# Optimization experiments

Measured on AMD Instinct MI355X. Metric: run time of the kernel, lower is better.

Reference implementation:

```python
import jax, jax.numpy as jnp
from jax import lax

D_MODEL = 1024
BATCH = 16
SEQ = 2048
DEPTH = 2

GRID_W = 64
CTX_LEN = 256
ROPE_THETA = 10000.0
NORM_EPS = 1e-6
NEG = -1e30

BRANCH_WIDTH = D_MODEL // 2
N_BRANCH = 3

A_HEAD = 64
A_HEADS = BRANCH_WIDTH // A_HEAD
A_DECAY_LORA = 64
A_ICLR_LORA = 64
A_GN_EPS = 64e-5
A_SHIFT_COLS = 3 * BRANCH_WIDTH + 2 * A_DECAY_LORA + 2 * A_ICLR_LORA

B_HEADS = 8
B_NOPE = 64
B_ROPE = 32
B_QK = B_NOPE + B_ROPE
B_V = BRANCH_WIDTH // B_HEADS
B_Q_LORA = 256
B_KV_LORA = 128
B_PROJ_COLS = B_Q_LORA + B_KV_LORA + B_ROPE
Q_BLOCK = 128

C_HEAD = 64
C_HEADS = BRANCH_WIDTH // C_HEAD
C_KV_HEADS = 2
C_GROUP = C_HEADS // C_KV_HEADS
C_KV_WIDTH = C_KV_HEADS * C_HEAD
C_PROJ_COLS = BRANCH_WIDTH + 2 * C_KV_WIDTH
WINDOW = 128
W_BLOCK = 128

IN_CUTS = (
    A_SHIFT_COLS,
    A_SHIFT_COLS + BRANCH_WIDTH,
    A_SHIFT_COLS + BRANCH_WIDTH + B_PROJ_COLS,
    A_SHIFT_COLS + 2 * BRANCH_WIDTH + B_PROJ_COLS,
    A_SHIFT_COLS + 2 * BRANCH_WIDTH + B_PROJ_COLS + C_PROJ_COLS,
    A_SHIFT_COLS + 3 * BRANCH_WIDTH + B_PROJ_COLS + C_PROJ_COLS,
)
N_IN = IN_CUTS[-1] + N_BRANCH * D_MODEL


def rms_norm(x, gain, eps=NORM_EPS):
    xf = x.astype(jnp.float32)
    y = xf * lax.rsqrt(jnp.mean(xf * xf, axis=-1, keepdims=True) + eps)
    return (y * gain.astype(jnp.float32)).astype(x.dtype)


def axial_rope_tables(n_tokens, rot_dim):
    rows = n_tokens // GRID_W
    row = jnp.repeat(jnp.arange(rows), GRID_W).astype(jnp.float32)
    col = jnp.tile(jnp.arange(GRID_W), rows).astype(jnp.float32)
    axis_dim = rot_dim // 2
    inv = ROPE_THETA ** (-(2.0 * jnp.arange(axis_dim // 2, dtype=jnp.float32)) / axis_dim)
    ang = jnp.concatenate([row[:, None] * inv, col[:, None] * inv], axis=-1)
    return jnp.cos(ang), jnp.sin(ang)


def apply_axial_rope(x, cos, sin):
    a = x.shape[-1] // 2
    q = a // 2
    c = cos[:, None, :].astype(x.dtype)
    s = sin[:, None, :].astype(x.dtype)

    def rot(xa, ca, sa):
        x1, x2 = xa[..., :q], xa[..., q:]
        return jnp.concatenate([x1 * ca - x2 * sa, x1 * sa + x2 * ca], axis=-1)

    return jnp.concatenate([rot(x[..., :a], c[..., :q], s[..., :q]),
                            rot(x[..., a:], c[..., q:], s[..., q:])], axis=-1)


def token_shift(z, mu_prev, mu_next):
    prev = jnp.pad(z[:, :-1], ((0, 0), (1, 0), (0, 0)))
    nxt = jnp.pad(z[:, 1:], ((0, 0), (0, 1), (0, 0)))
    return z + mu_prev * (prev - z) + mu_next * (nxt - z)


def rwkv7_prepare(z, mu_prev, mu_next, w0, w_up, a0, a_up, k_k, k_a):
    B, T, _ = z.shape
    z = token_shift(z, mu_prev, mu_next).astype(jnp.float32)
    r, k, v, wd, ad = jnp.split(
        z, [BRANCH_WIDTH, 2 * BRANCH_WIDTH, 3 * BRANCH_WIDTH, 3 * BRANCH_WIDTH + 2 * A_DECAY_LORA], axis=-1)
    wd = wd.reshape(B, T, 2, A_DECAY_LORA)
    ad = ad.reshape(B, T, 2, A_ICLR_LORA)
    w_log = -jax.nn.softplus(-(w0 + jnp.einsum('btdr,drc->btdc', jnp.tanh(wd), w_up))) - 0.5
    decay = jnp.exp(-jnp.exp(w_log))
    a = jax.nn.sigmoid(a0 + jnp.einsum('btdr,drc->btdc', ad, a_up))
    kk = (k * k_k).reshape(B, T, A_HEADS, A_HEAD)
    kk = kk * lax.rsqrt(jnp.maximum(jnp.sum(kk * kk, axis=-1, keepdims=True), 1e-24))
    k_dir = k[:, :, None, :] * (1.0 + (a - 1.0) * k_a)
    heads = lambda t: t.reshape(B, T, 2, A_HEADS, A_HEAD)
    return (r.reshape(B, T, A_HEADS, A_HEAD), v.reshape(B, T, A_HEADS, A_HEAD), kk,
            heads(decay), heads(k_dir), heads(a))


def rwkv7_scan(r, decay, k, v, kk, a, s0, reverse):
    def step(S, inp):
        r_t, w_t, k_t, v_t, kk_t, a_t = inp
        sa = jnp.einsum('bhvk,bhk->bhv', S, kk_t)
        S = (S * w_t[:, :, None, :] - sa[..., None] * (kk_t * a_t)[:, :, None, :]
             + v_t[..., None] * k_t[:, :, None, :])
        return S, jnp.einsum('bhvk,bhk->bhv', S, r_t)

    xs = tuple(jnp.swapaxes(t, 0, 1) for t in (r, decay, k, v, kk, a))
    s_final, ys = lax.scan(step, s0, xs, reverse=reverse)
    return s_final, jnp.swapaxes(ys, 0, 1)


def rwkv7_readout(y, r, v, k_dir, r_k, gn_g, gn_b, dtype):
    B, T = y.shape[:2]
    mu = jnp.mean(y, axis=-1, keepdims=True)
    var = jnp.mean(jnp.square(y - mu), axis=-1, keepdims=True)
    yn = ((y - mu) * lax.rsqrt(var + A_GN_EPS)).reshape(B, T, BRANCH_WIDTH) * gn_g + gn_b
    bonus = jnp.sum(r[:, :, None] * k_dir * r_k, axis=-1, keepdims=True) * v[:, :, None]
    return (yn + jnp.sum(bonus, axis=2).reshape(B, T, BRANCH_WIDTH)).astype(dtype)


def rwkv7_branch(za, zac, mu_prev, mu_next, w0, w_up, a0, a_up, k_k, k_a, r_k, gn_g, gn_b, ctx_out):
    lat = rwkv7_prepare(za, mu_prev, mu_next, w0, w_up, a0, a_up, k_k, k_a)
    cx = rwkv7_prepare(zac, mu_prev, mu_next, w0, w_up, a0, a_up, k_k, k_a)
    B = za.shape[0]
    s0 = jnp.zeros((B, A_HEADS, A_HEAD, A_HEAD), jnp.float32)
    y_lat = jnp.zeros(lat[0].shape, jnp.float32)
    y_ctx = jnp.zeros(cx[0].shape, jnp.float32)
    for d, rev in ((0, False), (1, True)):
        sel = lambda p: (p[0], p[3][:, :, d], p[4][:, :, d], p[1], p[2], p[5][:, :, d])
        s_ctx, yc = rwkv7_scan(*sel(cx), s0, rev)
        _, yl = rwkv7_scan(*sel(lat), s_ctx, rev)
        y_lat = y_lat + yl
        y_ctx = y_ctx + yc
    out_lat = rwkv7_readout(y_lat, lat[0], lat[1], lat[4], r_k, gn_g, gn_b, za.dtype)
    out_ctx = rwkv7_readout(y_ctx, cx[0], cx[1], cx[4], r_k, gn_g, gn_b, za.dtype) if ctx_out else None
    return out_lat, out_ctx


def mla_project(zb, q_ln, kv_ln, w_uq, w_ukv, qn_g, kn_g, rope):
    B, T, _ = zb.shape
    cq, ckv, kr = jnp.split(zb, [B_Q_LORA, B_Q_LORA + B_KV_LORA], axis=-1)
    q = (rms_norm(cq, q_ln) @ w_uq).reshape(B, T, B_HEADS, B_QK)
    kv = (rms_norm(ckv, kv_ln) @ w_ukv).reshape(B, T, B_HEADS, B_NOPE + B_V)
    k_nope, v = kv[..., :B_NOPE], kv[..., B_NOPE:]
    k = jnp.concatenate([k_nope, jnp.broadcast_to(kr[:, :, None, :], (B, T, B_HEADS, B_ROPE))], axis=-1)
    q = rms_norm(q, qn_g)
    k = rms_norm(k, kn_g)
    if rope is not None:
        cos, sin = rope
        q = jnp.concatenate([q[..., :B_NOPE], apply_axial_rope(q[..., B_NOPE:], cos, sin)], axis=-1)
        k = jnp.concatenate([k[..., :B_NOPE], apply_axial_rope(k[..., B_NOPE:], cos, sin)], axis=-1)
    return q, k, v


def dense_block_attention(q, k, v):
    B, T, H, Dq = q.shape
    nb = T // Q_BLOCK
    qb = jnp.swapaxes(q.reshape(B, nb, Q_BLOCK, H, Dq), 0, 1)

    def one(qx):
        s = jnp.einsum('bqhd,bkhd->bhqk', qx, k, preferred_element_type=jnp.float32) * (Dq ** -0.5)
        p = jax.nn.softmax(s, axis=-1).astype(v.dtype)
        return jnp.einsum('bhqk,bkhd->bqhd', p, v)

    o = lax.map(one, qb)
    return jnp.swapaxes(o, 0, 1).reshape(B, T, H * v.shape[-1])


def gqa_project(zc, qn_g, kn_g, rope):
    B, T, _ = zc.shape
    q, k, v = jnp.split(zc, [BRANCH_WIDTH, BRANCH_WIDTH + C_KV_WIDTH], axis=-1)
    q = rms_norm(q.reshape(B, T, C_HEADS, C_HEAD), qn_g)
    k = rms_norm(k.reshape(B, T, C_KV_HEADS, C_HEAD), kn_g)
    v = v.reshape(B, T, C_KV_HEADS, C_HEAD)
    if rope is not None:
        q = apply_axial_rope(q, *rope)
        k = apply_axial_rope(k, *rope)
    return q, k, v


def sink_gqa(q, k, v, sink, valid):
    B, Q, H, D = q.shape
    qg = q.reshape(B, Q, C_KV_HEADS, C_GROUP, D)
    s = jnp.einsum('bqkgd,bskd->bkgqs', qg, k, preferred_element_type=jnp.float32) * (D ** -0.5)
    s = jnp.where(valid, s, NEG)
    sk = jnp.broadcast_to(sink.astype(jnp.float32).reshape(C_KV_HEADS, C_GROUP, 1, 1), s.shape[:-1] + (1,))
    p = jax.nn.softmax(jnp.concatenate([s, sk], axis=-1), axis=-1)[..., :-1].astype(v.dtype)
    return jnp.einsum('bkgqs,bskd->bqkgd', p, v).reshape(B, Q, H * D)


def window_attention(q, k, v, kc, vc, sink):
    B, T, H, D = q.shape
    L = kc.shape[1]
    nb = T // W_BLOCK

    def band(t):
        tp = jnp.pad(t, ((0, 0), (W_BLOCK, W_BLOCK), (0, 0), (0, 0)))
        views = [tp[:, j * W_BLOCK: j * W_BLOCK + T].reshape(B, nb, W_BLOCK, C_KV_HEADS, D) for j in range(3)]
        return jnp.swapaxes(jnp.concatenate(views, axis=2), 0, 1)

    kb, vb = band(k), band(v)
    qb = jnp.swapaxes(q.reshape(B, nb, W_BLOCK, H, D), 0, 1)
    qi = jnp.arange(W_BLOCK)[:, None]
    kj = jnp.arange(3 * W_BLOCK)[None, :]
    kpos = jnp.arange(nb)[:, None, None] * W_BLOCK + kj - W_BLOCK
    valid = (jnp.abs(kj - W_BLOCK - qi) <= WINDOW)[None] & (kpos >= 0) & (kpos < T)
    valid = jnp.concatenate([valid, jnp.ones((nb, W_BLOCK, L), bool)], axis=-1)

    def one(args):
        qx, kx, vx, m = args
        return sink_gqa(qx, jnp.concatenate([kx, kc], axis=1), jnp.concatenate([vx, vc], axis=1), sink, m)

    o = lax.map(one, (qb, kb, vb, valid))
    return jnp.swapaxes(o, 0, 1).reshape(B, T, H * D)


def merge_branches(ys, gs, zg, w_branch_out, w_out):
    gates = jax.nn.sigmoid(zg).reshape(zg.shape[:-1] + (N_BRANCH, D_MODEL))
    m = gates[..., 0, :] * ((ys[0] * jax.nn.silu(gs[0])) @ w_branch_out[0])
    for n in range(1, N_BRANCH):
        m = m + gates[..., n, :] * ((ys[n] * jax.nn.silu(gs[n])) @ w_branch_out[n])
    return m @ w_out


def trunk_layer(x, xc, c, c_ctx, ada_w, ada_b, norm_g, w_in,
                a_mu_prev, a_mu_next, a_w0, a_w_up, a_a0, a_a_up, a_k_k, a_k_a, a_r_k, a_gn_g, a_gn_b,
                b_q_ln, b_kv_ln, b_w_uq, b_w_ukv, b_qn_g, b_kn_g,
                c_qn_g, c_kn_g, c_sink, w_branch_out, w_out, rope_b, rope_c, ctx_out):
    mod = jax.nn.silu(c) @ ada_w + ada_b
    mod_c = jax.nn.silu(c_ctx) @ ada_w + ada_b
    shift, scale, gate = jnp.split(mod[:, None, :], 3, axis=-1)
    shift_c, scale_c, gate_c = jnp.split(mod_c, 3, axis=-1)
    h = rms_norm(x, norm_g) * (1.0 + scale) + shift
    hc = rms_norm(xc, norm_g) * (1.0 + scale_c) + shift_c
# ... rest of the reference not shown
```

## Files before the change

kernel.hip:

```cpp
#include <hip/hip_runtime.h>
#include <hip/hip_cooperative_groups.h>
#include <stdint.h>
#include <stdio.h>
#include <string.h>
namespace cg = cooperative_groups;

typedef unsigned short bf16;
using bf16x8 = __attribute__((ext_vector_type(8))) short;
using f32x16 = __attribute__((ext_vector_type(16))) float;
typedef float float2v __attribute__((ext_vector_type(2)));
typedef uint32_t u32x4 __attribute__((ext_vector_type(4)));
typedef unsigned int u32x2v __attribute__((ext_vector_type(2)));
typedef float f32x4v __attribute__((ext_vector_type(4)));

#define DEV __device__ __forceinline__

constexpr int NROWS = 36864;
constexpr int TPB = 2304;
constexpr int NIN = 7584;

struct Params {
  const float *x, *c, *ctx, *c_ctx, *ada_w, *ada_b, *norm_g, *w_in, *a_mu_prev, *a_mu_next, *a_w0, *a_w_up,
      *a_a0, *a_a_up, *a_k_k, *a_k_a, *a_r_k, *a_gn_g, *a_gn_b, *b_q_ln, *b_kv_ln, *b_w_uq, *b_w_ukv, *b_qn_g,
      *b_kn_g, *c_qn_g, *c_kn_g, *c_sink, *w_branch_out, *w_out;
// ... 224 lines not shown
DEV void zero_acc(f32x16 (&acc)[2][NI]) {
#pragma unroll
  for (int a = 0; a < 2; a++)
#pragma unroll
    for (int b = 0; b < NI; b++)
#pragma unroll
      for (int r = 0; r < 16; r++) acc[a][b][r] = 0.f;
}
template <int NI, bool DEEP = true>
DEV void gemm_tile(f32x16 (&acc)[2][NI], const bf16* __restrict__ A, int lda, const bf16* __restrict__ Bt, int ldb,
                   int K, bf16* sA, bf16* sB) {
  int tid = tid_(), lane = tid & 63, wave = tid >> 6;
  int wm = wave >> 1, wn = wave & 1;
  int lr = tid >> 3, lc = (tid & 7) * 8;
  const bf16* Ap = A + (size_t)lr * lda + lc;
  const bf16* Bp = Bt + (size_t)lr * ldb + lc;
  u32x4 ra0[4], rb0[2 * NI], ra1[4], rb1[2 * NI];
#define G_LOAD(RA, RB, KOFF)                                                              \
  {                                                                                       \
    _Pragma("unroll") for (int i = 0; i < 4; i++) RA[i] = *(const u32x4*)(Ap + (size_t)(32 * i) * lda + (KOFF));      \
    _Pragma("unroll") for (int i = 0; i < 2 * NI; i++) RB[i] = *(const u32x4*)(Bp + (size_t)(32 * i) * ldb + (KOFF)); \
  }
#define G_STEP(RA, RB, KNEXT)                                                             \
  {                                                                                       \
    lds_barrier();                                                                        \
    _Pragma("unroll") for (int i = 0; i < 4; i++) *(u32x4*)(sA + (lr + 32 * i) * LDT + lc) = RA[i];      \
    _Pragma("unroll") for (int i = 0; i < 2 * NI; i++) *(u32x4*)(sB + (lr + 32 * i) * LDT + lc) = RB[i]; \
    lds_barrier();                                                                        \
    if ((KNEXT) < K) G_LOAD(RA, RB, KNEXT)                                                \
    _Pragma("unroll") for (int ks = 0; ks < 4; ks++) {                                    \
      bf16x8 af[2], bfr[NI];                                                              \
      _Pragma("unroll") for (int mi = 0; mi < 2; mi++)                                    \
        af[mi] = *(const bf16x8*)(sA + (wm * 64 + mi * 32 + (lane & 31)) * LDT + ks * 16 + (lane >> 5) * 8);          \
      _Pragma("unroll") for (int ni = 0; ni < NI; ni++)                                   \
        bfr[ni] = *(const bf16x8*)(sB + (wn * NI * 32 + ni * 32 + (lane & 31)) * LDT + ks * 16 + (lane >> 5) * 8);    \
      _Pragma("unroll") for (int mi = 0; mi < 2; mi++)                                    \
        _Pragma("unroll") for (int ni = 0; ni < NI; ni++)                                 \
          acc[mi][ni] = __builtin_amdgcn_mfma_f32_32x32x16_bf16(bfr[ni], af[mi], acc[mi][ni], 0, 0, 0);                \
    }                                                                                     \
      \
    if (DEEP) {                                                                           \
    __builtin_amdgcn_sched_group_barrier(0x100, 2 + NI, 0);                               \
    __builtin_amdgcn_sched_group_barrier(0x008, 1, 0);                                    \
    __builtin_amdgcn_sched_group_barrier(0x100, NI == 1 ? 2 : 1, 0);                      \
    _Pragma("unroll") for (int q_ = 0; q_ < (NI == 1 ? 7 : 11); q_++) {                   \
      __builtin_amdgcn_sched_group_barrier(0x008, 1, 0);                                  \
      __builtin_amdgcn_sched_group_barrier(0x100, 1, 0);                                  \
    }                                                                                     \
    __builtin_amdgcn_sched_group_barrier(0x008, NI == 1 ? 0 : 4, 0);                      \
    }                                                                                     \
  }
  G_LOAD(ra0, rb0, 0)
  if (DEEP) {
    if (64 < K) G_LOAD(ra1, rb1, 64)
    for (int k0 = 0; k0 < K; k0 += 128) {
      G_STEP(ra0, rb0, k0 + 128)
      if (k0 + 64 < K) G_STEP(ra1, rb1, k0 + 192)
    }
  } else {
    for (int k0 = 0; k0 < K; k0 += 64) G_STEP(ra0, rb0, k0 + 64)
  }
#undef G_LOAD
#undef G_STEP
}
template <int NI>
DEV void stage_tile(const f32x16 (&acc)[2][NI], bf16* sC) {
  constexpr int LDC = NI * 64 + 8;
  int tid = tid_();
  int lane = tid & 63, wave = tid >> 6;
  int wm = wave >> 1, wn = wave & 1;
  __syncthreads();
#pragma unroll
  for (int mi = 0; mi < 2; mi++)
#pragma unroll
    for (int ni = 0; ni < NI; ni++)
#pragma unroll
      for (int g = 0; g < 4; g++) {
        int row = wm * 64 + mi * 32 + (lane & 31);
        int col = wn * NI * 32 + ni * 32 + 8 * g + 4 * (lane >> 5);
        uint2 v;
        v.x = pack2(acc[mi][ni][4 * g], acc[mi][ni][4 * g + 1]);
        v.y = pack2(acc[mi][ni][4 * g + 2], acc[mi][ni][4 * g + 3]);
        *(uint2*)(sC + row * LDC + col) = v;
      }
  __syncthreads();
}
#define TILE_CHUNKS(NI_, sC_, ...)                                            \
  {                                                                           \
    constexpr int LDC_ = NI_ * 64 + 8;                                        \
    int tid__ = tid_();                                                       \
    _Pragma("unroll") for (int it_ = 0; it_ < NI_ * 4; it_++) {               \
      int c_ = tid__ + it_ * 256;                                             \
      int trow = c_ / (NI_ * 8), tcol = (c_ % (NI_ * 8)) * 8;                 \
      u32x4 cv = *(const u32x4*)(sC_ + trow * LDC_ + tcol);                   \
      __VA_ARGS__                                                             \
    }                                                                         \
  }

__device__ void phase_gemm1(PRef p, bf16* sA, bf16* sB) {
  const int xcd_ = bid_() & 7, per_ = gridDim.x >> 3;
  for (int t = bid_() >> 3; t < 36 * 24; t += per_) {
    int rt = xcd_ + 8 * (t / 24), ct = t % 24;
    f32x16 acc[2][2];
    zero_acc<2>(acc);
    gemm_tile<2>(acc, p.HY + (size_t)rt * 128 * 1024, 1024, p.WT1 + (size_t)ct * 128 * 1024, 1024, 1024, sA, sB);
    bf16* dst;
    int ld, c0;
    if (ct < 14) { dst = p.ZA; ld = 1792; c0 = ct * 128; }
    else if (ct < 18) { dst = p.ZB; ld = 512; c0 = (ct - 14) * 128; }
    else { dst = p.ZC; ld = 768; c0 = (ct - 18) * 128; }
    stage_tile<2>(acc, sA);
    TILE_CHUNKS(2, sA, { *(u32x4*)(dst + (size_t)(rt * 128 + trow) * ld + c0 + tcol) = cv; })
  }
}

__device__ void phase_p3a(PRef p, bf16* sA, bf16* sB, int vb, int vg) {
  const int xcd_ = vb & 7, per_ = vg >> 3;
  for (int t = vb >> 3; t < 36 * 14; t += per_) {
    int rt = xcd_ + 8 * (t / 14), ct = t % 14;
    f32x16 acc[2][2];
    zero_acc<2>(acc);
    if (ct < 6) {
      gemm_tile<2>(acc, p.ZB + (size_t)rt * 128 * 512, 512, p.WUQ + (size_t)ct * 128 * 256, 256, 256, sA, sB);
      stage_tile<2>(acc, sA);
      TILE_CHUNKS(2, sA, { *(u32x4*)(p.Q + (size_t)(rt * 128 + trow) * 768 + ct * 128 + tcol) = cv; })
    } else {
      int c2 = ct - 6;
      gemm_tile<2>(acc, p.ZB + (size_t)rt * 128 * 512 + 256, 512, p.WUKV + (size_t)c2 * 128 * 128, 128, 128, sA, sB);
      stage_tile<2>(acc, sA);
      TILE_CHUNKS(2, sA, { *(u32x4*)(p.KV + (size_t)(rt * 128 + trow) * 1024 + c2 * 128 + tcol) = cv; })
    }
  }
}

DEV float group8_sum(float v) {
  v += dpp_mov<0xB1>(v);
  v += dpp_mov<0x4E>(v);
  v += dpp_mov<0x141>(v);
  return v;
}
DEV float lane_xor2(float v) { return dpp_mov<0x4E>(v); }
DEV float bflo(uint32_t u) { return __uint_as_float(u << 16); }
DEV float bfhi(uint32_t u) { return __uint_as_float(u & 0xffff0000u); }
__device__ void phase_p3b(PRef p, int l, float* smem, int vb, int vg) {
  (void)smem;
  int tid = tid_();
  int wave = tid >> 6, lane = tid & 63;
  int gw = vb * 4 + wave, nw = vg * 4;
  int h = lane >> 3, sub = lane & 7;
  int hfB = (sub >> 1) & 1;
  const float* qn_g = p.b_qn_g + l * 96;
  const float* kn_g = p.b_kn_g + l * 96;
  const float* cq_g = p.c_qn_g + l * 64;
  const float* ck_g = p.c_kn_g + l * 64;
  float gqN[8], gqR[4], gkN[16], gkR[4], gkRp[4], gcq[8], gck[8];
#pragma unroll
  for (int j = 0; j < 8; j++) { gqN[j] = qn_g[sub * 8 + j]; gcq[j] = cq_g[sub * 8 + j]; gck[j] = ck_g[sub * 8 + j]; }
#pragma unroll
  for (int j = 0; j < 4; j++) {
    gqR[j] = qn_g[64 + sub * 4 + j];
    gkR[j] = kn_g[64 + sub * 4 + j];
    gkRp[j] = kn_g[64 + ((sub ^ 2) * 4) + j];
  }
#pragma unroll
  for (int j = 0; j < 16; j++) gkN[j] = kn_g[(sub & 3) * 16 + j];
  for (int R = gw; R < NROWS; R += nw) {
    int tp = R % TPB;
    bool lat = tp >= 256;
    int t = lat ? tp - 256 : 0;
    const bf16* zb = p.ZB + (size_t)R * 512;
    bf16* q = p.Q + (size_t)R * 768;
    bf16* kv = p.KV + (size_t)R * 1024;
    bf16* kr = p.KR + (size_t)R * 256;
    bf16* zc = p.ZC + (size_t)R * 768;
    const float* tabB = p.ROPE + (size_t)t * 96;
    const float* tabC = tabB + 32;
    uint2 cq2 = *(const uint2*)(zb + lane * 4);
    uint32_t ckv2 = *(const uint32_t*)(zb + 256 + lane * 2);
    uint2 krO = *(const uint2*)(zb + 384 + sub * 4);
    uint2 krP = *(const uint2*)(zb + 384 + (sub ^ 2) * 4);
    u32x4 qN = *(const u32x4*)(q + h * 96 + sub * 8);
    uint2 qR = *(const uint2*)(q + h * 96 + 64 + sub * 4);
    u32x4 kv0 = *(const u32x4*)(kv + h * 128 + sub * 16);
    u32x4 kv1 = *(const u32x4*)(kv + h * 128 + sub * 16 + 8);
    u32x4 cqv = *(const u32x4*)(zc + h * 64 + sub * 8);
    u32x4 ckv = *(const u32x4*)(zc + 512 + (h & 1) * 64 + sub * 8);
    int axis = sub >> 2;
    f32x4v tB0 = *(const f32x4v*)(tabB + 2 * (axis * 8 + (sub & 1) * 4));
    f32x4v tB1 = *(const f32x4v*)(tabB + 2 * (axis * 8 + (sub & 1) * 4) + 4);
    f32x4v tC[4];
#pragma unroll
    for (int i = 0; i < 4; i++) tC[i] = *(const f32x4v*)(tabC + 2 * (axis * 16 + (sub & 1) * 8) + 4 * i);
    float ss = bflo(cq2.x) * bflo(cq2.x) + bfhi(cq2.x) * bfhi(cq2.x) + bflo(cq2.y) * bflo(cq2.y) + bfhi(cq2.y) * bfhi(cq2.y);
    float rq = rsqrtf(wave_sum(ss) * (1.f / 256.f) + 1e-6f);
    ss = bflo(ckv2) * bflo(ckv2) + bfhi(ckv2) * bfhi(ckv2);
    float rkv = rsqrtf(wave_sum(ss) * (1.f / 128.f) + 1e-6f);
    float krv[4] = {bflo(krO.x), bfhi(krO.x), bflo(krO.y), bfhi(krO.y)};
    float krp[4] = {bflo(krP.x), bfhi(krP.x), bflo(krP.y), bfhi(krP.y)};
    float sskr = group8_sum(krv[0] * krv[0] + krv[1] * krv[1] + krv[2] * krv[2] + krv[3] * krv[3]);
    float csB[4] = {tB0.x, tB0.z, tB1.x, tB1.z}, snB[4] = {tB0.y, tB0.w, tB1.y, tB1.w};
    {
      float vN[8], vR[4];
#pragma unroll
      for (int j = 0; j < 4; j++) { vN[2 * j] = bflo(qN[j]) * rq; vN[2 * j + 1] = bfhi(qN[j]) * rq; }
      vR[0] = bflo(qR.x) * rq; vR[1] = bfhi(qR.x) * rq; vR[2] = bflo(qR.y) * rq; vR[3] = bfhi(qR.y) * rq;
      float s2 = 0.f;
#pragma unroll
      for (int j = 0; j < 8; j++) s2 += vN[j] * vN[j];
#pragma unroll
      for (int j = 0; j < 4; j++) s2 += vR[j] * vR[j];
      float r = rsqrtf(group8_sum(s2) * (1.f / 96.f) + 1e-6f);
      u32x4 oN;
#pragma unroll
      for (int j = 0; j < 4; j++) oN[j] = pack2(vN[2 * j] * r * gqN[2 * j], vN[2 * j + 1] * r * gqN[2 * j + 1]);
      float oR[4];
#pragma unroll
      for (int j = 0; j < 4; j++) {
        float own = vR[j] * r * gqR[j];
        float par = lane_xor2(own);
        float x1 = hfB ? par : own, x2 = hfB ? own : par;
        float ro = hfB ? x1 * snB[j] + x2 * csB[j] : x1 * csB[j] - x2 * snB[j];
        oR[j] = lat ? ro : own;
      }
      *(u32x4*)(q + h * 96 + sub * 8) = oN;
      *(uint2*)(q + h * 96 + 64 + sub * 4) = make_uint2(pack2(oR[0], oR[1]), pack2(oR[2], oR[3]));
    }
    {
      float e16[16];
#pragma unroll
      for (int j = 0; j < 4; j++) {
        e16[2 * j] = bflo(kv0[j]) * rkv; e16[2 * j + 1] = bfhi(kv0[j]) * rkv;
        e16[8 + 2 * j] = bflo(kv1[j]) * rkv; e16[8 + 2 * j + 1] = bfhi(kv1[j]) * rkv;
      }
      float s2 = 0.f;
#pragma unroll
      for (int j = 0; j < 16; j++) s2 += e16[j] * e16[j];
      if (sub >= 4) s2 = 0.f;
      float rk = rsqrtf((group8_sum(s2) + sskr) * (1.f / 96.f) + 1e-6f);
      u32x4 o0, o1;
#pragma unroll
      for (int j = 0; j < 4; j++) {
        float a0 = e16[2 * j], a1 = e16[2 * j + 1], b0 = e16[8 + 2 * j], b1 = e16[8 + 2 * j + 1];
        if (sub < 4) {
          a0 *= rk * gkN[2 * j]; a1 *= rk * gkN[2 * j + 1];
          b0 *= rk * gkN[8 + 2 * j]; b1 *= rk * gkN[8 + 2 * j + 1];
        }
        o0[j] = pack2(a0, a1);
        o1[j] = pack2(b0, b1);
      }
      *(u32x4*)(kv + h * 128 + sub * 16) = o0;
      *(u32x4*)(kv + h * 128 + sub * 16 + 8) = o1;
      float oR[4];
#pragma unroll
      for (int j = 0; j < 4; j++) {
        float own = krv[j] * rk * gkR[j];
        float par = krp[j] * rk * gkRp[j];
        float x1 = hfB ? par : own, x2 = hfB ? own : par;
        float ro = hfB ? x1 * snB[j] + x2 * csB[j] : x1 * csB[j] - x2 * snB[j];
        oR[j] = lat ? ro : own;
      }
      *(uint2*)(kr + h * 32 + sub * 4) = make_uint2(pack2(oR[0], oR[1]), pack2(oR[2], oR[3]));
    }
    {
      float csC[8], snC[8];
#pragma unroll
      for (int i = 0; i < 4; i++) { csC[2 * i] = tC[i].x; snC[2 * i] = tC[i].y; csC[2 * i + 1] = tC[i].z; snC[2 * i + 1] = tC[i].w; }
#pragma unroll
      for (int pass = 0; pass < 2; pass++) {
        u32x4 raw = pass == 0 ? cqv : ckv;
        float v8[8];
#pragma unroll
        for (int j = 0; j < 4; j++) { v8[2 * j] = bflo(raw[j]); v8[2 * j + 1] = bfhi(raw[j]); }
        float s2 = 0.f;
#pragma unroll
        for (int j = 0; j < 8; j++) s2 += v8[j] * v8[j];
        float r = rsqrtf(group8_sum(s2) * (1.f / 64.f) + 1e-6f);
        float o8[8];
#pragma unroll
        for (int j = 0; j < 8; j++) {
          float own = v8[j] * r * (pass == 0 ? gcq[j] : gck[j]);
          float par = lane_xor2(own);
          float x1 = hfB ? par : own, x2 = hfB ? own : par;
          float ro = hfB ? x1 * snC[j] + x2 * csC[j] : x1 * csC[j] - x2 * snC[j];
          o8[j] = lat ? ro : own;
        }
        u32x4 ov;
#pragma unroll
        for (int j = 0; j < 4; j++) ov[j] = pack2(o8[2 * j], o8[2 * j + 1]);
        if (pass == 0) *(u32x4*)(zc + h * 64 + sub * 8) = ov;
        else if (lane < 16) *(u32x4*)(zc + 512 + h * 64 + sub * 8) = ov;
      }
    }
  }
}

typedef short s16x4 __attribute__((ext_vector_type(4)));
struct AttnSm {
  bf16 K[128 * 104];
  bf16 V[128 * 96];
};
template <int DQK>
__device__ void attn_item(const bf16* Qp, int ldq, const bf16* K1, int ldk1, const bf16* K2, int ldk2, const bf16* V,
                          int ldv, int seg0_row, int seg0_tiles, int seg1_row, int seg1_tiles, int qrow0, bool masked0,
                          float scale, bool has_sink, float sink, bf16* O, int ldo, AttnSm* sm, const float* kgain) {
  constexpr int NKS = DQK / 16;
  constexpr int CPK = DQK / 8;
  int tid = tid_(), lane = tid & 63, wave = tid >> 6;
  int hh = lane >> 5;
  int qi = wave * 32 + (lane & 31);
  int qrow = qrow0 + qi;
  bf16x8 qf[NKS];
#pragma unroll
  for (int ks = 0; ks < NKS; ks++) qf[ks] = *(const bf16x8*)(Qp + (size_t)qi * ldq + ks * 16 + hh * 8);
  f32x16 o[2];
#pragma unroll
  for (int db = 0; db < 2; db++)
#pragma unroll
    for (int r = 0; r < 16; r++) o[db][r] = 0.f;
  const float scale2 = scale * 1.4426950408889634f;
  float gmax = 0.f;
  for (int dd = 0; dd < DQK; dd++) gmax = fmaxf(gmax, fabsf(kgain[dd]));
  float qn2 = 0.f;
#pragma unroll
  for (int ks = 0; ks < NKS; ks++)
#pragma unroll
    for (int j = 0; j < 8; j++) { float qv = bf2f((bf16)qf[ks][j]); qn2 += qv * qv; }
  {
    u32x2v r2 = __builtin_amdgcn_permlane32_swap(__float_as_uint(qn2), __float_as_uint(qn2), false, false);
    qn2 = __uint_as_float(r2[0]) + __uint_as_float(r2[1]);
  }
  const float m = fmaxf(sqrtf(qn2) * sqrtf((float)DQK) * gmax * 1.01f * scale2, has_sink ? sink * 1.4426950408889634f : -1e30f);
  float lsum = has_sink ? __builtin_amdgcn_exp2f(sink * 1.4426950408889634f - m) : 0.f;
  seg0_tiles >>= 1;
  seg1_tiles >>= 1;
  int ntiles = seg0_tiles + seg1_tiles;
  constexpr int KCH = (128 * CPK) / 256;
  u32x4 kreg[KCH], vreg[4];
  auto issue_loads = [&](int tt) {
    int krow0 = tt < seg0_tiles ? seg0_row + tt * 128 : seg1_row + (tt - seg0_tiles) * 128;
#pragma unroll
    for (int it = 0; it < KCH; it++) {
      int c = tid + it * 256;
      int key = c / CPK, ch = c % CPK;
      const bf16* src = ch < 8 ? K1 + (size_t)(krow0 + key) * ldk1 + ch * 8 : K2 + (size_t)(krow0 + key) * ldk2 + (ch - 8) * 8;
      kreg[it] = *(const u32x4*)src;
    }
#pragma unroll
    for (int it = 0; it < 4; it++) {
      int c = tid + it * 256;
      int key = c >> 3, ch = c & 7;
      vreg[it] = *(const u32x4*)(V + (size_t)(krow0 + key) * ldv + ch * 8);
    }
  };
  issue_loads(0);
  for (int tt = 0; tt < ntiles; tt++) {
    int krow0 = tt < seg0_tiles ? seg0_row + tt * 128 : seg1_row + (tt - seg0_tiles) * 128;
    bool msk = masked0 && tt < seg0_tiles;
    lds_barrier();
#pragma unroll
    for (int it = 0; it < KCH; it++) {
      int c = tid + it * 256;
      int key = c / CPK, ch = c % CPK;
      *(u32x4*)(sm->K + key * 104 + ch * 8) = kreg[it];
    }
#pragma unroll
    for (int it = 0; it < 4; it++) {
      int c = tid + it * 256;
      int key = c >> 3, ch = c & 7;
      *(u32x4*)(sm->V + key * 96 + ch * 8) = vreg[it];
    }
    lds_barrier();
    if (tt + 1 < ntiles) issue_loads(tt + 1);
    f32x16 s[4];
#pragma unroll
    for (int kb = 0; kb < 4; kb++) {
#pragma unroll
      for (int r = 0; r < 16; r++) s[kb][r] = 0.f;
#pragma unroll
      for (int ks = 0; ks < NKS; ks++) {
        bf16x8 a = *(const bf16x8*)(sm->K + (kb * 32 + (lane & 31)) * 104 + ks * 16 + hh * 8);
        s[kb] = __builtin_amdgcn_mfma_f32_32x32x16_bf16(a, qf[ks], s[kb], 0, 0, 0);
      }
    }
    float psum = 0.f;
#pragma unroll
    for (int kb = 0; kb < 4; kb++)
#pragma unroll
      for (int r = 0; r < 16; r++) {
        float v = s[kb][r];
        if (msk) {
          int key = kb * 32 + (r & 3) + 8 * (r >> 2) + 4 * hh;
          int d = (krow0 + key) - qrow;
          if (d > 128 || d < -128) v = -1e30f;
        }
        float pv = __builtin_amdgcn_exp2f(__builtin_fmaf(v, scale2, -m));
        s[kb][r] = pv;
        psum += pv;
      }
    lsum += psum;
#pragma unroll
    for (int kb = 0; kb < 4; kb++)
#pragma unroll
      for (int s2 = 0; s2 < 2; s2++) {
        u32x4 pfu;
#pragma unroll
        for (int j = 0; j < 4; j++) pfu[j] = pack2(s[kb][8 * s2 + 2 * j], s[kb][8 * s2 + 2 * j + 1]);
        bf16x8 pf = __builtin_bit_cast(bf16x8, pfu);
#pragma unroll
        for (int db = 0; db < 2; db++) {
          typedef __attribute__((address_space(3))) s16x4* lds_s4p;
          const bf16* vb = sm->V + (kb * 32 + 16 * s2 + 4 * hh + ((lane & 15) >> 2)) * 96 + db * 32 + 16 * ((lane >> 4) & 1) + 4 * (lane & 3);
          s16x4 lo = __builtin_amdgcn_ds_read_tr16_b64_v4i16((lds_s4p)vb);
          s16x4 hi = __builtin_amdgcn_ds_read_tr16_b64_v4i16((lds_s4p)(vb + 8 * 96));
          bf16x8 vf;
          vf[0] = lo[0]; vf[1] = lo[1]; vf[2] = lo[2]; vf[3] = lo[3];
          vf[4] = hi[0]; vf[5] = hi[1]; vf[6] = hi[2]; vf[7] = hi[3];
          o[db] = __builtin_amdgcn_mfma_f32_32x32x16_bf16(vf, pf, o[db], 0, 0, 0);
        }
      }
  }
  {
    u32x2v r2 = __builtin_amdgcn_permlane32_swap(__float_as_uint(lsum), __float_as_uint(lsum), false, false);
    lsum = __uint_as_float(r2[0]) + __uint_as_float(r2[1]);
    if (has_sink) lsum -= __builtin_amdgcn_exp2f(sink * 1.4426950408889634f - m);
  }
  float inv = 1.f / lsum;
#pragma unroll
  for (int db = 0; db < 2; db++)
#pragma unroll
    for (int g = 0; g < 4; g++) {
      int dv = db * 32 + 8 * g + 4 * hh;
      uint2 ov;
      ov.x = pack2(o[db][4 * g] * inv, o[db][4 * g + 1] * inv);
      ov.y = pack2(o[db][4 * g + 2] * inv, o[db][4 * g + 3] * inv);
      *(uint2*)(O + (size_t)qi * ldo + dv) = ov;
    }
}

__device__ void attn_dispatch(PRef p, int l, int it, AttnSm* sm) {
  const int nA = 2048, nB = (l == 0) ? 256 : 0, nC = 2048;
  if (it < nA + nB) {
    int b, h, row0, ktiles;
    if (it < nA) { b = it >> 7; h = (it >> 4) & 7; int qt = it & 15; row0 = b * TPB + 256 + qt * 128; ktiles = 36; }
    else { int j = it - nA; b = j >> 4; h = (j >> 1) & 7; int qt = j & 1; row0 = b * TPB + qt * 128; ktiles = 4; }
    attn_item<96>(p.Q + (size_t)row0 * 768 + h * 96, 768, p.KV + h * 128, 1024, p.KR + h * 32, 256, p.KV + h * 128 + 64,
                  1024, b * TPB, ktiles, 0, 0, row0, false, 0.10206207261596575f, false, 0.f,
                  p.ZB + (size_t)row0 * 512 + h * 64, 512, sm, p.b_kn_g + l * 96);
  } else {
    int j = it - nA - nB;
    float sink;
    int b, h, row0, s0row, s0t, s1row, s1t;
    bool msk;
    if (j < nC) {
      b = j >> 7; h = (j >> 4) & 7; int qt = j & 15;
      row0 = b * TPB + 256 + qt * 128;
      int lo = (qt - 1) * 128; if (lo < 0) lo = 0;
      int hi = (qt + 2) * 128; if (hi > 2048) hi = 2048;
      s0row = b * TPB + 256 + lo; s0t = (hi - lo) / 64; s1row = b * TPB; s1t = 4; msk = true;
    } else {
      int jj = j - nC;
      b = jj >> 4; h = (jj >> 1) & 7; int qt = jj & 1;
      row0 = b * TPB + qt * 128; s0row = b * TPB; s0t = 4; s1row = 0; s1t = 0; msk = false;
    }
    sink = p.c_sink[l * 8 + h];
    int kvh = h >> 2;
    attn_item<64>(p.ZC + (size_t)row0 * 768 + h * 64, 768, p.ZC + 512 + kvh * 64, 768, nullptr, 0, p.ZC + 640 + kvh * 64, 768,
                  s0row, s0t, s1row, s1t, row0, msk, 0.125f, true, sink, p.ZC + (size_t)row0 * 768 + h * 64, 768, sm, p.c_kn_g + l * 64);
  }
}

struct ScanRec {
  float w[64], kk[64], kka[64], kd[64], r[64], v[64];
};
struct ScanSm {
  ScanRec rec[2][16];
  float st[4][2][64];
  float xch[2 * 2 * 64 * 4];
};
DEV int scan_row(int b, int d, int s) {
  bool isctx = s < 256;
  int pos = isctx ? (d ? 255 - s : s) : (d ? 2047 - (s - 256) : s - 256);
  return b * TPB + (isctx ? 0 : 256) + pos;
}
struct PrepConst {
  int cols[5];
  float mup[5], mun[5];
  float w0v, a0v, kkc, kac, rkc;
  uint32_t wu[32], au[32];
};
struct PrepRaw {
  bf16 zc[5], zp[5], zn[5];
  float fp, fn;
  int row;
};
DEV void prep_load(PRef p, const PrepConst& pc, int b, int d, int s, PrepRaw& rw) {
  bool isctx = s < 256;
  int pos = isctx ? (d ? 255 - s : s) : (d ? 2047 - (s - 256) : s - 256);
  int seglen = isctx ? 256 : 2048;
  int row = b * TPB + (isctx ? 0 : 256) + pos;
  rw.row = row;
  bool hp = pos > 0, hn = pos < seglen - 1;
  const bf16* z = p.ZA + (size_t)row * 1792;
  const bf16* zpp = hp ? z - 1792 : z;
  const bf16* znp = hn ? z + 1792 : z;
  rw.fp = hp ? 1.f : 0.f;
  rw.fn = hn ? 1.f : 0.f;
#pragma unroll
  for (int i = 0; i < 5; i++) {
    int col = pc.cols[i];
    rw.zc[i] = z[col];
    rw.zp[i] = zpp[col];
    rw.zn[i] = znp[col];
  }
}
typedef __bf16 bf16v2 __attribute__((ext_vector_type(2)));
DEV float dot2bf(uint32_t a, uint32_t b, float c) {
  return __builtin_amdgcn_fdot2_f32_bf16(*(bf16v2*)&a, *(bf16v2*)&b, c, false);
}
DEV void prep_compute(PRef p, const PrepConst& pc, const PrepRaw& rw, int h, int d, ScanRec* rc, float* stw, int lane) {
  float vals[5];
#pragma unroll
  for (int i = 0; i < 5; i++) {
    float zc = bf2f(rw.zc[i]), zp = rw.fp * bf2f(rw.zp[i]), zn = rw.fn * bf2f(rw.zn[i]);
    vals[i] = zc + pc.mup[i] * (zp - zc) + pc.mun[i] * (zn - zc);
  }
  float rv = vals[0], kv = vals[1], vv = vals[2];
  float th = 1.f - __fdividef(2.f, 1.f + __expf(2.f * vals[3]));
  bf16* stb = (bf16*)stw;
  wbar();
  stb[lane] = f2bf(th);
  stb[64 + lane] = f2bf(vals[4]);
  wbar();
  float wl0 = pc.w0v, wl1 = 0.f, al0 = pc.a0v, al1 = 0.f;
  const uint4* st4 = (const uint4*)stw;
#pragma unroll
  for (int g = 0; g < 8; g++) {
    uint4 t = st4[g];
    uint4 u = st4[8 + g];
    wl0 = dot2bf(t.x, pc.wu[4 * g], wl0);
    wl1 = dot2bf(t.y, pc.wu[4 * g + 1], wl1);
    wl0 = dot2bf(t.z, pc.wu[4 * g + 2], wl0);
    wl1 = dot2bf(t.w, pc.wu[4 * g + 3], wl1);
    al0 = dot2bf(u.x, pc.au[4 * g], al0);
    al1 = dot2bf(u.y, pc.au[4 * g + 1], al1);
    al0 = dot2bf(u.z, pc.au[4 * g + 2], al0);
    al1 = dot2bf(u.w, pc.au[4 * g + 3], al1);
  }
  float wl = wl0 + wl1, al = al0 + al1;
  float zz = -wl;
  float sp = zz > 20.f ? zz : __logf(1.f + __expf(zz));
  float wlog = -sp - 0.5f;
  float dec = __expf(-__expf(wlog));
  float a = __fdividef(1.f, 1.f + __expf(-al));
  float kkv = kv * pc.kkc;
  float ssk = wave_sum(kkv * kkv);
  kkv *= rsqrtf(fmaxf(ssk, 1e-24f));
  float kdv = kv * (1.f + (a - 1.f) * pc.kac);
  float bon = wave_sum(rv * kdv * pc.rkc);
  rc->w[lane] = dec;
  rc->kk[lane] = kkv;
  rc->kka[lane] = kkv * a;
  rc->kd[lane] = kdv;
  rc->r[lane] = rv;
  rc->v[lane] = vv;
  if (lane == 0) p.SB[(size_t)rw.row * 16 + d * 8 + h] = bon;
}
DEV void prep_compute2(PRef p, const PrepConst& pc, const PrepRaw& rwA, const PrepRaw& rwB, int h, int d,
                       ScanRec* rcA, ScanRec* rcB, float* stw, int lane, float& Dprev) {
  float valsA[5], valsB[5];
#pragma unroll
  for (int i = 0; i < 5; i++) {
    float zc = bf2f(rwA.zc[i]), zp = rwA.fp * bf2f(rwA.zp[i]), zn = rwA.fn * bf2f(rwA.zn[i]);
    valsA[i] = zc + pc.mup[i] * (zp - zc) + pc.mun[i] * (zn - zc);
    float zc2 = bf2f(rwB.zc[i]), zp2 = rwB.fp * bf2f(rwB.zp[i]), zn2 = rwB.fn * bf2f(rwB.zn[i]);
    valsB[i] = zc2 + pc.mup[i] * (zp2 - zc2) + pc.mun[i] * (zn2 - zc2);
  }
  float thA = 1.f - __fdividef(2.f, 1.f + __expf(2.f * valsA[3]));
  float thB = 1.f - __fdividef(2.f, 1.f + __expf(2.f * valsB[3]));
  bf16* stb = (bf16*)stw;
  wbar();
  stb[lane] = f2bf(thA);
  stb[64 + lane] = f2bf(valsA[4]);
  stb[128 + lane] = f2bf(thB);
  stb[192 + lane] = f2bf(valsB[4]);
  wbar();
  float wA0 = pc.w0v, wA1 = 0.f, aA0 = pc.a0v, aA1 = 0.f;
  float wB0 = pc.w0v, wB1 = 0.f, aB0 = pc.a0v, aB1 = 0.f;
  const uint4* st4 = (const uint4*)stw;
#pragma unroll
  for (int g = 0; g < 8; g++) {
    uint4 tA = st4[g], uA = st4[8 + g], tB = st4[16 + g], uB = st4[24 + g];
    uint32_t w0 = pc.wu[4 * g], w1 = pc.wu[4 * g + 1], w2 = pc.wu[4 * g + 2], w3 = pc.wu[4 * g + 3];
    uint32_t u0 = pc.au[4 * g], u1 = pc.au[4 * g + 1], u2 = pc.au[4 * g + 2], u3 = pc.au[4 * g + 3];
    wA0 = dot2bf(tA.x, w0, wA0); wB0 = dot2bf(tB.x, w0, wB0);
    wA1 = dot2bf(tA.y, w1, wA1); wB1 = dot2bf(tB.y, w1, wB1);
    wA0 = dot2bf(tA.z, w2, wA0); wB0 = dot2bf(tB.z, w2, wB0);
    wA1 = dot2bf(tA.w, w3, wA1); wB1 = dot2bf(tB.w, w3, wB1);
    aA0 = dot2bf(uA.x, u0, aA0); aB0 = dot2bf(uB.x, u0, aB0);
    aA1 = dot2bf(uA.y, u1, aA1); aB1 = dot2bf(uB.y, u1, aB1);
    aA0 = dot2bf(uA.z, u2, aA0); aB0 = dot2bf(uB.z, u2, aB0);
    aA1 = dot2bf(uA.w, u3, aA1); aB1 = dot2bf(uB.w, u3, aB1);
  }
  float zzA = -(wA0 + wA1), zzB = -(wB0 + wB1);
  float spA = zzA > 20.f ? zzA : __logf(1.f + __expf(zzA));
  float spB = zzB > 20.f ? zzB : __logf(1.f + __expf(zzB));
  float decA = __expf(-__expf(-spA - 0.5f)), decB = __expf(-__expf(-spB - 0.5f));
  float aA = __fdividef(1.f, 1.f + __expf(-(aA0 + aA1))), aB = __fdividef(1.f, 1.f + __expf(-(aB0 + aB1)));
  float kkA = valsA[1] * pc.kkc, kkB = valsB[1] * pc.kkc;
  float ssA = wave_sum(kkA * kkA), ssB = wave_sum(kkB * kkB);
  kkA *= rsqrtf(fmaxf(ssA, 1e-24f));
  kkB *= rsqrtf(fmaxf(ssB, 1e-24f));
  float kdA = valsA[1] * (1.f + (aA - 1.f) * pc.kac), kdB = valsB[1] * (1.f + (aB - 1.f) * pc.kac);
  float bonA = wave_sum(valsA[0] * kdA * pc.rkc), bonB = wave_sum(valsB[0] * kdB * pc.rkc);
  float DA = Dprev * decA, DB = DA * decB;
  float iDA = __fdividef(1.f, DA), iDB = __fdividef(1.f, DB);
  rcA->w[lane] = DA; rcB->w[lane] = DB;
  rcA->kk[lane] = kkA * Dprev; rcB->kk[lane] = kkB * DA;
  rcA->kka[lane] = kkA * aA * iDA; rcB->kka[lane] = kkB * aB * iDB;
  rcA->kd[lane] = kdA * iDA; rcB->kd[lane] = kdB * iDB;
  rcA->r[lane] = valsA[0] * DA; rcB->r[lane] = valsB[0] * DB;
  rcA->v[lane] = valsA[2]; rcB->v[lane] = valsB[2];
  Dprev = DB;
  if (lane == 0) {
    p.SB[(size_t)rwA.row * 16 + d * 8 + h] = bonA;
    p.SB[(size_t)rwB.row * 16 + d * 8 + h] = bonB;
  }
}
#define CBAR asm volatile("" ::: "memory")
#define PIN2(x, y) asm volatile("" : "+v"(x), "+v"(y) : : "memory")
template <int G>
DEV void ldg(f32x4v (&bb)[8], const ScanRec* rc, int kh) {
  if (G < 2) {
#pragma unroll
    for (int q = 0; q < 4; q++) bb[q] = *(const f32x4v*)&rc->kk[32 * kh + 16 * G + 4 * q];
  } else {
    constexpr int o = G - 2;
#pragma unroll
    for (int jj = 0; jj < 2; jj++) {
      int k0 = 32 * kh + 4 * (2 * o + jj);
      bb[4 * jj + 0] = *(const f32x4v*)&rc->w[k0];
      bb[4 * jj + 1] = *(const f32x4v*)&rc->kka[k0];
      bb[4 * jj + 2] = *(const f32x4v*)&rc->kd[k0];
      bb[4 * jj + 3] = *(const f32x4v*)&rc->r[k0];
    }
  }
}
template <int G>
DEV void cmpg(const f32x4v (&bb)[8], float2v (&S)[16], float2v& a0, float2v& a1, float nsa, float vv, float2v& y0, float2v& y1) {
  if (G < 2) {
#pragma unroll
    for (int q = 0; q < 4; q++) {
      int j = 4 * G + q;
      a0 += S[2 * j] * float2v{bb[q].x, bb[q].y};
      a1 += S[2 * j + 1] * float2v{bb[q].z, bb[q].w};
    }
  } else {
    constexpr int o = G - 2;
#pragma unroll
    for (int jj = 0; jj < 2; jj++) {
      int j = 2 * o + jj;
      f32x4v w4 = bb[4 * jj], q4 = bb[4 * jj + 1], d4 = bb[4 * jj + 2], r4 = bb[4 * jj + 3];
      float2v s0 = S[2 * j] * float2v{w4.x, w4.y} + nsa * float2v{q4.x, q4.y} + vv * float2v{d4.x, d4.y};
      float2v s1 = S[2 * j + 1] * float2v{w4.z, w4.w} + nsa * float2v{q4.z, q4.w} + vv * float2v{d4.z, d4.w};
      S[2 * j] = s0;
      S[2 * j + 1] = s1;
      y0 += s0 * float2v{r4.x, r4.y};
      y1 += s1 * float2v{r4.z, r4.w};
    }
  }
}
DEV void scan_publish(f32x4v* mine, float sa_p, float y_p, int tag) {
  f32x4v v;
  v.x = sa_p; v.y = y_p; v.z = __int_as_float(tag); v.w = 0.f;
  *mine = v;
  asm volatile("" ::: "memory");
}
DEV void scan_collect(const f32x4v* theirs, int tag, float& sa_o, float& y_o) {
  f32x4v o;
  while (true) {
    o = *(const volatile __attribute__((address_space(3))) f32x4v*)theirs;
    if (__all(__float_as_int(o.z) == tag)) break;
  }
  asm volatile("" ::: "memory");
  sa_o = o.x;
  y_o = o.y;
}
#define PIN4(a, b, c, d) asm volatile("" : "+v"(a), "+v"(b), "+v"(c), "+v"(d) : : "memory")
#define SCAN_G(G, BUFC, BUFL)                                                  \
  ldg<((G) + 2) % 6>(BUFL, rc, kh);                                            \
  CBAR;                                                                        \
  cmpg<G>(BUFC, S, a0, a1, nsa, vv, y0, y1);                                   \
  PIN2(a0, a1);
#define SCAN_PRE(O, BUFC, BUFL, LDSTMT, KQ)                                    \
  LDSTMT;                                                                      \
  CBAR;                                                                        \
  _Pragma("unroll") for (int jj = 0; jj < 2; jj++) {                           \
    int j = 2 * (O) + jj;                                                      \
    f32x4v w4 = BUFC[4 * jj], d4 = BUFC[4 * jj + 2];                           \
    S[2 * j] = S[2 * j] * float2v{w4.x, w4.y} + vv * float2v{d4.x, d4.y};      \
    S[2 * j + 1] = S[2 * j + 1] * float2v{w4.z, w4.w} + vv * float2v{d4.z, d4.w}; \
    KQ[2 * jj] = BUFC[4 * jj + 1];                                             \
    KQ[2 * jj + 1] = BUFC[4 * jj + 3];                                         \
  }                                                                            \
  PIN4(S[4 * (O)], S[4 * (O) + 1], S[4 * (O) + 2], S[4 * (O) + 3]);
#define SCAN_POST(O, KQ)                                                       \
  _Pragma("unroll") for (int jj = 0; jj < 2; jj++) {                           \
    int j = 2 * (O) + jj;                                                      \
    f32x4v q4 = KQ[2 * jj], r4 = KQ[2 * jj + 1];                               \
    float2v s0 = S[2 * j] + nsa * float2v{q4.x, q4.y};                         \
    float2v s1 = S[2 * j + 1] + nsa * float2v{q4.z, q4.w};                     \
    S[2 * j] = s0;                                                             \
    S[2 * j + 1] = s1;                                                         \
    y0 += s0 * float2v{r4.x, r4.y};                                            \
    y1 += s1 * float2v{r4.z, r4.w};                                            \
  }
__device__ void scan_chain(PRef p, int l, int chain, ScanSm* sm) {
  int b = chain >> 4, h = (chain >> 1) & 7, d = chain & 1;
  int tid = tid_(), wave = tid >> 6, lane = tid & 63;
  f32x4v* xch = (f32x4v*)sm->xch;
  __syncthreads();
  if (wave < 2) {
    xch[(0 * 2 + wave) * 64 + lane] = f32x4v{0.f, 0.f, 0.f, 0.f};
    xch[(1 * 2 + wave) * 64 + lane] = f32x4v{0.f, 0.f, 0.f, 0.f};
  }
  __syncthreads();
  if (wave < 2) __builtin_amdgcn_s_setprio(3); else __builtin_amdgcn_s_setprio(3);
  if (wave < 2) {
    const int kh = wave;
    float S[32];
#pragma unroll
    for (int j = 0; j < 32; j++) S[j] = 0.f;
    bf16* Y = p.HY + (size_t)d * NROWS * 512 + h * 64 + lane;
    float yprev = 0.f;
    int rowcur = b * TPB + (d ? 255 : 0), rowprev = rowcur;
    const int rstep = d ? -1 : 1;
    const int ko = 32 * kh + (lane & 15);
    float Akk0, Akk1, Aw0, Aw1, Aq0, Aq1, Ad0, Ad1, Ar0, Ar1, Av;
    float Bkk0, Bkk1, Bw0, Bw1, Bq0, Bq1, Bd0, Bd1, Br0, Br1, Bv;
#define LDSET(P, RC)                                                           \
  P##kk0 = (RC)->kk[ko]; P##kk1 = (RC)->kk[ko + 16];                           \
  P##w0 = (RC)->w[ko]; P##w1 = (RC)->w[ko + 16];                               \
  P##q0 = (RC)->kka[ko]; P##q1 = (RC)->kka[ko + 16];                           \
  P##d0 = (RC)->kd[ko]; P##d1 = (RC)->kd[ko + 16];                             \
  P##r0 = (RC)->r[ko]; P##r1 = (RC)->r[ko + 16];                               \
  P##v = (RC)->v[lane];
#define DPPF(J, ACC, BC, SRC) asm("v_fmac_f32_dpp %0, %1, %2 row_newbcast:" #J " row_mask:0xf bank_mask:0xf" : "+v"(ACC) : "v"(BC), "v"(SRC));
#define DPPM(J, DST, BC) asm("v_mul_f32_dpp %0, %1, %0 row_newbcast:" #J " row_mask:0xf bank_mask:0xf" : "+v"(DST) : "v"(BC));
#define REP16(M, ...) M(0, __VA_ARGS__) M(1, __VA_ARGS__) M(2, __VA_ARGS__) M(3, __VA_ARGS__) M(4, __VA_ARGS__) M(5, __VA_ARGS__) \
  M(6, __VA_ARGS__) M(7, __VA_ARGS__) M(8, __VA_ARGS__) M(9, __VA_ARGS__) M(10, __VA_ARGS__) M(11, __VA_ARGS__) M(12, __VA_ARGS__) \
  M(13, __VA_ARGS__) M(14, __VA_ARGS__) M(15, __VA_ARGS__)
#define OP_SA(J, G, BC) DPPF(J, sacc[2 * G + (J & 1)], BC, S[16 * G + J])
#define OP_PRE1(J, G, BCW) DPPM(J, S[16 * G + J], BCW)
#define OP_PRE2(J, G, BCD) DPPF(J, S[16 * G + J], BCD, vv)
#define OP_POST(J, G, BCQ, BCR) DPPF(J, S[16 * G + J], BCQ, nsa) DPPF(J, yacc[2 * G + (J & 1)], BCR, S[16 * G + J])
#define SCAN_STEP(P, SIDX)                                                     \
  {                                                                            \
    const int s_ = (SIDX);                                                     \
    const int par_ = s_ & 1;                                                   \
    float sacc[4] = {0.f, 0.f, 0.f, 0.f};                                      \
    REP16(OP_SA, 0, P##kk0)                                                    \
    REP16(OP_SA, 1, P##kk1)                                                    \
    float sa_p = (sacc[0] + sacc[1]) + (sacc[2] + sacc[3]);                    \
    scan_publish(&xch[(par_ * 2 + kh) * 64 + lane], sa_p, yprev, s_ + 1);      \
    float vv = P##v;                                                           \
    REP16(OP_PRE2, 0, P##d0)                                                   \
      \
    f32x4v early_ = *(const volatile __attribute__((address_space(3))) f32x4v*)&xch[(par_ * 2 + (1 - kh)) * 64 + lane]; \
    REP16(OP_PRE2, 1, P##d1)                                                   \
    float sa_o, y_o;                                                           \
    if (__all(__float_as_int(early_.z) == s_ + 1)) { sa_o = early_.x; y_o = early_.y; }                 \
// ... 452 lines not shown
```

Baseline: 5.805 ms.

## Use online softmax in attention and skip fully masked key sub-blocks

Replaces the precomputed Cauchy-Schwarz upper bound on the softmax max (from the query norm and key gains) with a per-tile online-softmax running max, rescaling the accumulator and sum when the max changes. Also skips the QK and PV MFMAs for 32-key sub-blocks that lie entirely outside the sliding window. This removes the gain scan and query-norm reduction and some wasted matrix work in the windowed branch. In exchange it adds a cross-lane max reduction, an extra pass over the scores, and a conditional accumulator rescale on every tile.

```diff
diff --git a/kernel.hip b/kernel.hip
--- a/kernel.hip
+++ b/kernel.hip
@@ -550,7 +550,7 @@
 template <int DQK>
 __device__ void attn_item(const bf16* Qp, int ldq, const bf16* K1, int ldk1, const bf16* K2, int ldk2, const bf16* V,
                           int ldv, int seg0_row, int seg0_tiles, int seg1_row, int seg1_tiles, int qrow0, bool masked0,
-                          float scale, bool has_sink, float sink, bf16* O, int ldo, AttnSm* sm, const float* kgain) {
+                          float scale, bool has_sink, float sink, bf16* O, int ldo, AttnSm* sm) {
   constexpr int NKS = DQK / 16;
   constexpr int CPK = DQK / 8;
   int tid = tid_(), lane = tid & 63, wave = tid >> 6;
@@ -566,19 +566,8 @@
 #pragma unroll
     for (int r = 0; r < 16; r++) o[db][r] = 0.f;
   const float scale2 = scale * 1.4426950408889634f;
-  float gmax = 0.f;
-  for (int dd = 0; dd < DQK; dd++) gmax = fmaxf(gmax, fabsf(kgain[dd]));
-  float qn2 = 0.f;
-#pragma unroll
-  for (int ks = 0; ks < NKS; ks++)
-#pragma unroll
-    for (int j = 0; j < 8; j++) { float qv = bf2f((bf16)qf[ks][j]); qn2 += qv * qv; }
-  {
-    u32x2v r2 = __builtin_amdgcn_permlane32_swap(__float_as_uint(qn2), __float_as_uint(qn2), false, false);
-    qn2 = __uint_as_float(r2[0]) + __uint_as_float(r2[1]);
-  }
-  const float m = fmaxf(sqrtf(qn2) * sqrtf((float)DQK) * gmax * 1.01f * scale2, has_sink ? sink * 1.4426950408889634f : -1e30f);
-  float lsum = has_sink ? __builtin_amdgcn_exp2f(sink * 1.4426950408889634f - m) : 0.f;
+  float m = has_sink ? sink * 1.4426950408889634f : -1e30f;
+  float lsum = has_sink ? 1.f : 0.f;
   seg0_tiles >>= 1;
   seg1_tiles >>= 1;
   int ntiles = seg0_tiles + seg1_tiles;
@@ -619,18 +608,26 @@
     }
     lds_barrier();
     if (tt + 1 < ntiles) issue_loads(tt + 1);
+    const int qlo_ = qrow0 + wave * 32;
+    bool skipkb[4];
+#pragma unroll
+    for (int kb = 0; kb < 4; kb++) {
+      int klo_ = krow0 + kb * 32;
+      skipkb[kb] = msk && ((klo_ - (qlo_ + 31) > 128) || (qlo_ - (klo_ + 31) > 128));
+    }
     f32x16 s[4];
 #pragma unroll
     for (int kb = 0; kb < 4; kb++) {
 #pragma unroll
       for (int r = 0; r < 16; r++) s[kb][r] = 0.f;
+      if (skipkb[kb]) continue;
 #pragma unroll
       for (int ks = 0; ks < NKS; ks++) {
         bf16x8 a = *(const bf16x8*)(sm->K + (kb * 32 + (lane & 31)) * 104 + ks * 16 + hh * 8);
         s[kb] = __builtin_amdgcn_mfma_f32_32x32x16_bf16(a, qf[ks], s[kb], 0, 0, 0);
       }
     }
-    float psum = 0.f;
+    float mx = -1e30f;
 #pragma unroll
     for (int kb = 0; kb < 4; kb++)
 #pragma unroll
@@ -640,16 +637,42 @@
           int key = kb * 32 + (r & 3) + 8 * (r >> 2) + 4 * hh;
           int d = (krow0 + key) - qrow;
           if (d > 128 || d < -128) v = -1e30f;
+          s[kb][r] = v;
         }
-        float pv = __builtin_amdgcn_exp2f(__builtin_fmaf(v, scale2, -m));
+        mx = fmaxf(mx, v);
+      }
+    {
+      u32x2v r2 = __builtin_amdgcn_permlane32_swap(__float_as_uint(mx), __float_as_uint(mx), false, false);
+      mx = fmaxf(__uint_as_float(r2[0]), __uint_as_float(r2[1]));
+    }
+    float m_new = fmaxf(m, mx * scale2);
+    float alpha = __builtin_amdgcn_exp2f(m - m_new);
+    float psum = 0.f;
+#pragma unroll
+    for (int kb = 0; kb < 4; kb++)
+#pragma unroll
+      for (int r = 0; r < 16; r++) {
+        float pv = skipkb[kb] ? 0.f : __builtin_amdgcn_exp2f(__builtin_fmaf(s[kb][r], scale2, -m_new));
         s[kb][r] = pv;
         psum += pv;
       }
-    lsum += psum;
+    {
+      u32x2v r2 = __builtin_amdgcn_permlane32_swap(__float_as_uint(psum), __float_as_uint(psum), false, false);
+      psum = __uint_as_float(r2[0]) + __uint_as_float(r2[1]);
+    }
+    lsum = lsum * alpha + psum;
+    if (!__all(m_new == m)) {
+#pragma unroll
+      for (int db = 0; db < 2; db++)
+#pragma unroll
+        for (int r = 0; r < 16; r++) o[db][r] *= alpha;
+    }
+    m = m_new;
 #pragma unroll
     for (int kb = 0; kb < 4; kb++)
 #pragma unroll
       for (int s2 = 0; s2 < 2; s2++) {
+        if (skipkb[kb]) continue;
         u32x4 pfu;
 #pragma unroll
         for (int j = 0; j < 4; j++) pfu[j] = pack2(s[kb][8 * s2 + 2 * j], s[kb][8 * s2 + 2 * j + 1]);
@@ -667,11 +690,6 @@
         }
       }
   }
-  {
-    u32x2v r2 = __builtin_amdgcn_permlane32_swap(__float_as_uint(lsum), __float_as_uint(lsum), false, false);
-    lsum = __uint_as_float(r2[0]) + __uint_as_float(r2[1]);
-    if (has_sink) lsum -= __builtin_amdgcn_exp2f(sink * 1.4426950408889634f - m);
-  }
   float inv = 1.f / lsum;
 #pragma unroll
   for (int db = 0; db < 2; db++)
@@ -693,7 +711,7 @@
     else { int j = it - nA; b = j >> 4; h = (j >> 1) & 7; int qt = j & 1; row0 = b * TPB + qt * 128; ktiles = 4; }
     attn_item<96>(p.Q + (size_t)row0 * 768 + h * 96, 768, p.KV + h * 128, 1024, p.KR + h * 32, 256, p.KV + h * 128 + 64,
                   1024, b * TPB, ktiles, 0, 0, row0, false, 0.10206207261596575f, false, 0.f,
-                  p.ZB + (size_t)row0 * 512 + h * 64, 512, sm, p.b_kn_g + l * 96);
+                  p.ZB + (size_t)row0 * 512 + h * 64, 512, sm);
   } else {
     int j = it - nA - nB;
     float sink;
@@ -713,7 +731,7 @@
     sink = p.c_sink[l * 8 + h];
     int kvh = h >> 2;
     attn_item<64>(p.ZC + (size_t)row0 * 768 + h * 64, 768, p.ZC + 512 + kvh * 64, 768, nullptr, 0, p.ZC + 640 + kvh * 64, 768,
-                  s0row, s0t, s1row, s1t, row0, msk, 0.125f, true, sink, p.ZC + (size_t)row0 * 768 + h * 64, 768, sm, p.c_kn_g + l * 64);
+                  s0row, s0t, s1row, s1t, row0, msk, 0.125f, true, sink, p.ZC + (size_t)row0 * 768 + h * 64, 768, sm);
   }
 }
 
```

Measured after the change: 5.713 ms. No clear change (-1.6%).
